# Kernel tuning notes

Measured on AMD Instinct MI355X. Metric: run time of the kernel, lower is better.

Reference implementation:

```python
import jax, jax.numpy as jnp
from jax import lax
import numpy as np

D_MODEL = 2048
BATCH = 1
SEQ = 8192
DEPTH = 4

GRID_W = 64
CTX_LEN = 256
EPS = 1e-6
N_MOD = 6
N_BRANCH = 4
BRANCH_W = D_MODEL // 4
A_HEADS = 8
A_KV_HEADS = 2
A_HEAD_DIM = BRANCH_W // A_HEADS
A_WINDOW = 128
A_BLOCK = 128
ROPE_THETA = 10000.0
B_HEADS = 8
B_HEAD_DIM = BRANCH_W // B_HEADS
NB_ROWS = 8
NB_COLS = 16
C_WIDTH = BRANCH_W
C_BLOCKS = 4
C_BLOCK_W = C_WIDTH // C_BLOCKS
C_CONV = 4
C_POW = 8.0
D_WIDTH = BRANCH_W
D_CONV = 3
FFN_HIDDEN = -(-(8 * D_MODEL) // (3 * 256)) * 256
COL_SIZES = (A_HEADS * A_HEAD_DIM, A_KV_HEADS * A_HEAD_DIM, A_KV_HEADS * A_HEAD_DIM,
             BRANCH_W, BRANCH_W, BRANCH_W,
             C_WIDTH, C_WIDTH,
             D_WIDTH, D_WIDTH, D_WIDTH,
             N_BRANCH * D_MODEL)
IN_COLS = sum(COL_SIZES)


F32 = jnp.float32


def _rmsnorm(x, g):
    x32 = x.astype(F32)
    y = x32 * lax.rsqrt(jnp.mean(x32 * x32, axis=-1, keepdims=True) + EPS)
    return y.astype(x.dtype) * g


def _modulate(xn, shift, scale):
    return xn * (1 + scale) + shift


def _split_cols(z):
    return jnp.split(z, np.cumsum(COL_SIZES)[:-1].tolist(), axis=-1)


def _heads(z, n, d):
    return z.reshape(z.shape[0], z.shape[1], n, d)


def _rope_1d(x, pos):
    half = x.shape[-1] // 2
    freqs = ROPE_THETA ** (-jnp.arange(half, dtype=F32) / half)
    ang = pos.astype(F32)[:, None] * freqs[None, :]
    cos = jnp.cos(ang)[None, :, None, :]
    sin = jnp.sin(ang)[None, :, None, :]
    x32 = x.astype(F32)
    x1, x2 = x32[..., :half], x32[..., half:]
    return jnp.concatenate([x1 * cos - x2 * sin, x1 * sin + x2 * cos], axis=-1).astype(x.dtype)


def _rope_2d(x, row, col):
    d = x.shape[-1] // 2
    return jnp.concatenate([_rope_1d(x[..., :d], row), _rope_1d(x[..., d:], col)], axis=-1)


def _dwconv(x, w, left):
    K, T = w.shape[0], x.shape[1]
    xp = jnp.pad(x, ((0, 0), (left, K - 1 - left), (0, 0)))
    out = xp[:, 0:T] * w[0]
    for j in range(1, K):
        out = out + xp[:, j:j + T] * w[j]
    return out


def _window_gqa(q, k, v, qc, kc, vc, sink, with_ctx):
    bsz, seq = q.shape[0], q.shape[1]
    nb = seq // A_BLOCK
    grp = A_HEADS // A_KV_HEADS
    scale = A_HEAD_DIM ** -0.5
    qb = q.reshape(bsz, nb, A_BLOCK, A_KV_HEADS, grp, A_HEAD_DIM)

    def band(t):
        tp = jnp.pad(t, ((0, 0), (A_BLOCK, A_BLOCK), (0, 0), (0, 0)))
        tp = tp.reshape(bsz, nb + 2, A_BLOCK, A_KV_HEADS, A_HEAD_DIM)
        return jnp.concatenate([tp[:, :-2], tp[:, 1:-1], tp[:, 2:]], axis=2)

    kb, vb = band(k), band(v)
    qpos = jnp.arange(seq).reshape(nb, A_BLOCK)
    kpos = (jnp.arange(nb) * A_BLOCK - A_BLOCK)[:, None] + jnp.arange(3 * A_BLOCK)[None, :]
    mask = ((jnp.abs(qpos[:, :, None] - kpos[:, None, :]) <= A_WINDOW)
            & (kpos >= 0)[:, None, :] & (kpos < seq)[:, None, :])
    s_loc = jnp.einsum('bnqhgd,bnkhd->bnhgqk', qb, kb).astype(F32) * scale
    s_loc = jnp.where(mask[None, :, None, None], s_loc, -jnp.inf)
    s_ctx = jnp.einsum('bnqhgd,blhd->bnhgql', qb, kc).astype(F32) * scale
    sink_g = sink.astype(F32).reshape(A_KV_HEADS, grp)
    s_sink = jnp.broadcast_to(sink_g[None, None, :, :, None, None], s_loc.shape[:-1] + (1,))
    p = jax.nn.softmax(jnp.concatenate([s_loc, s_ctx, s_sink], axis=-1), axis=-1).astype(v.dtype)
    nk, nc = 3 * A_BLOCK, kc.shape[1]
    o = (jnp.einsum('bnhgqk,bnkhd->bnqhgd', p[..., :nk], vb)
         + jnp.einsum('bnhgql,blhd->bnqhgd', p[..., nk:nk + nc], vc))
    o = o.reshape(bsz, seq, A_HEADS * A_HEAD_DIM)
    if not with_ctx:
        return o, None
    L = qc.shape[1]
    qcg = qc.reshape(bsz, L, A_KV_HEADS, grp, A_HEAD_DIM)
    sc = jnp.einsum('blhgd,bmhd->bhglm', qcg, kc).astype(F32) * scale
    sc_sink = jnp.broadcast_to(sink_g[None, :, :, None, None], sc.shape[:-1] + (1,))
    pc = jax.nn.softmax(jnp.concatenate([sc, sc_sink], axis=-1), axis=-1).astype(vc.dtype)
    oc = jnp.einsum('bhglm,bmhd->blhgd', pc[..., :L], vc).reshape(bsz, L, A_HEADS * A_HEAD_DIM)
    return o, oc


def _neighbourhood_attn(q, k, v, qc, kc, vc, rel_bias, with_ctx):
    bsz, seq = q.shape[0], q.shape[1]
    rows = seq // GRID_W
    wr = min(NB_ROWS, rows)
    scale = B_HEAD_DIM ** -0.5
    r = jnp.arange(rows)
    row_idx = jnp.clip(r - wr // 2, 0, rows - wr)[:, None] + jnp.arange(wr)[None, :]
    cq = jnp.arange(GRID_W)
    cstart = jnp.clip(cq - NB_COLS // 2, 0, GRID_W - NB_COLS)
    col_ok = (cq[None, :] >= cstart[:, None]) & (cq[None, :] < cstart[:, None] + NB_COLS)
    dr = row_idx - r[:, None] + NB_ROWS - 1
    dc = jnp.clip(cq[None, :] - cq[:, None] + NB_COLS - 1, 0, 2 * NB_COLS - 2)
    bias = rel_bias.astype(F32)[:, dr[:, None, :, None], dc[None, :, None, :]]
    q5 = q.reshape(bsz, rows, GRID_W, B_HEADS, B_HEAD_DIM)

    def gather_rows(t):
        return t.reshape(bsz, rows, GRID_W, B_HEADS, B_HEAD_DIM)[:, row_idx]

    k6, v6 = gather_rows(k), gather_rows(v)
    s_loc = jnp.einsum('brqhd,brikhd->bhrqik', q5, k6).astype(F32) * scale + bias[None]
    s_loc = jnp.where(col_ok[:, None, :], s_loc, -jnp.inf).reshape(bsz, B_HEADS, rows, GRID_W, wr * GRID_W)
    s_ctx = jnp.einsum('brqhd,blhd->bhrql', q5, kc).astype(F32) * scale
    p = jax.nn.softmax(jnp.concatenate([s_loc, s_ctx], axis=-1), axis=-1).astype(v.dtype)
    nk = wr * GRID_W
    p_loc = p[..., :nk].reshape(bsz, B_HEADS, rows, GRID_W, wr, GRID_W)
    o = (jnp.einsum('bhrqik,brikhd->brqhd', p_loc, v6)
         + jnp.einsum('bhrql,blhd->brqhd', p[..., nk:], vc))
    o = o.reshape(bsz, seq, B_HEADS * B_HEAD_DIM)
    if not with_ctx:
        return o, None
    L = qc.shape[1]
    sc = jnp.einsum('blhd,bmhd->bhlm', qc, kc).astype(F32) * scale
    pc = jax.nn.softmax(sc, axis=-1).astype(vc.dtype)
    oc = jnp.einsum('bhlm,bmhd->blhd', pc, vc).reshape(bsz, L, B_HEADS * B_HEAD_DIM)
    return o, oc


def _rglru_gates(u, w_a, b_a, w_x, b_x, lam):
    bsz, T, _ = u.shape
    u32 = u.astype(F32)
    ub = u32.reshape(bsz, T, C_BLOCKS, C_BLOCK_W)
    r = jax.nn.sigmoid(jnp.einsum('btnc,ncd->btnd', ub, w_a.astype(F32)).reshape(bsz, T, C_WIDTH) + b_a.astype(F32))
    i = jax.nn.sigmoid(jnp.einsum('btnc,ncd->btnd', ub, w_x.astype(F32)).reshape(bsz, T, C_WIDTH) + b_x.astype(F32))
    log_a = -C_POW * r * jax.nn.softplus(-lam.astype(F32))
    return jnp.exp(log_a), jnp.sqrt(-jnp.expm1(2.0 * log_a)) * (i * u32)


def _linear_scan(a, b, h0, reverse):
    def combine(e1, e2):
        return e1[0] * e2[0], e2[0] * e1[1] + e2[1]
    acum, bcum = lax.associative_scan(combine, (a, b), axis=1, reverse=reverse)
    return acum * h0[:, None, :] + bcum


def _rglru_bidir(xr, xrc, conv_w, conv_b, w_a, b_a, w_x, b_x, lam, with_ctx):
    u = _dwconv(xr, conv_w, C_CONV // 2) + conv_b
    uc = _dwconv(xrc, conv_w, C_CONV // 2) + conv_b
    lat, ctxs = [], []
    for d in range(2):
        rev = d == 1
        ac, bc = _rglru_gates(uc, w_a[d], b_a[d], w_x[d], b_x[d], lam[d])
        sc = _linear_scan(ac, bc, jnp.zeros_like(bc[:, 0]), rev)
        h0 = sc[:, 0] if rev else sc[:, -1]
        a, b = _rglru_gates(u, w_a[d], b_a[d], w_x[d], b_x[d], lam[d])
        lat.append(_linear_scan(a, b, h0, rev))
        ctxs.append(sc)
    h_lat = (lat[0] + lat[1]).astype(xr.dtype)
    h_ctx = (ctxs[0] + ctxs[1]).astype(xrc.dtype) if with_ctx else None
    return h_lat, h_ctx


def _merge(branches, gate_logits, b_gate, w_branch, w_out):
    g = jax.nn.sigmoid(gate_logits.reshape(gate_logits.shape[:-1] + (N_BRANCH, D_MODEL)) + b_gate)
    merged = g[..., 0, :] * (branches[0] @ w_branch[0])
    for k in range(1, N_BRANCH):
        merged = merged + g[..., k, :] * (branches[k] @ w_branch[k])
    return merged @ w_out


def _token_mixers(h, hc, row, col, w_in, b_gate, a_sink, nb_bias, c_conv_w, c_conv_b,
                  c_w_a, c_b_a, c_w_x, c_b_x, c_lam, d_conv_w, w_branch, w_out, with_ctx):
    qa, ka, va, qb, kb, vb, xr, gr, xd, bd, cd, gt = _split_cols(h @ w_in)
    qac, kac, vac, qbc, kbc, vbc, xrc, grc, xdc, bdc, cdc, gtc = _split_cols(hc @ w_in)
    ya, yac = _window_gqa(_rope_2d(_heads(qa, A_HEADS, A_HEAD_DIM), row, col),
                          _rope_2d(_heads(ka, A_KV_HEADS, A_HEAD_DIM), row, col),
                          _heads(va, A_KV_HEADS, A_HEAD_DIM),
                          _heads(qac, A_HEADS, A_HEAD_DIM), _heads(kac, A_KV_HEADS, A_HEAD_DIM),
                          _heads(vac, A_KV_HEADS, A_HEAD_DIM), a_sink, with_ctx)
    yb, ybc = _neighbourhood_attn(_heads(qb, B_HEADS, B_HEAD_DIM), _heads(kb, B_HEADS, B_HEAD_DIM),
                                  _heads(vb, B_HEADS, B_HEAD_DIM), _heads(qbc, B_HEADS, B_HEAD_DIM),
                                  _heads(kbc, B_HEADS, B_HEAD_DIM), _heads(vbc, B_HEADS, B_HEAD_DIM),
                                  nb_bias, with_ctx)
    hr, hrc = _rglru_bidir(xr, xrc, c_conv_w, c_conv_b, c_w_a, c_b_a, c_w_x, c_b_x, c_lam, with_ctx)
    yr = hr * jax.nn.gelu(gr)
    yd = bd * _dwconv(cd * xd, d_conv_w, D_CONV // 2)
    y = _merge([ya, yb, yr, yd], gt, b_gate, w_branch, w_out)
    if not with_ctx:
        return y, None
    yrc = hrc * jax.nn.gelu(grc)
    ydc = bdc * _dwconv(cdc * xdc, d_conv_w, D_CONV // 2)
    yc = _merge([yac, ybc, yrc, ydc], gtc, b_gate, w_branch, w_out)
    return y, yc


def _swiglu(h, w_ffn_in, w_ffn_out):
    g, u = jnp.split(h @ w_ffn_in, 2, axis=-1)
    return (jax.nn.silu(g) * u) @ w_ffn_out


def setup_inputs(seed: int = 0) -> dict:
    key = jax.random.key(seed)
    ks = jax.random.split(key, 26)
    n = jax.random.normal
    D = D_MODEL
    lam_u = jax.random.uniform(ks[16], (DEPTH, 2, C_WIDTH), F32, 0.9, 0.999)
    lam_s = lam_u ** (1.0 / C_POW)
    return {
        "x": n(ks[0], (BATCH, SEQ, D), F32),
        "c": n(ks[1], (BATCH, D), F32),
# ... rest of the reference not shown
```

## Files before the change

kernel.hip:

```cpp
#include <hip/hip_runtime.h>
#include <cstdio>
#include <cstdint>
namespace pg8 {
#define PG8_LAS __attribute__((address_space(3)))
typedef unsigned short bf16_t;
typedef short bf16x8 __attribute__((ext_vector_type(8)));
typedef float f32x4 __attribute__((ext_vector_type(4)));
typedef unsigned u32x4 __attribute__((ext_vector_type(4)));
constexpr int BM = 256, BK = 64, HALF = 128, HTB = HALF * BK * 2  , STAGE_BYTES = 8 * HTB, NXCD = 8, WGM = 8;

__host__ __device__ __forceinline__ int lds_byte(int r, int c) { const int st = (r >> 4) * 2 + (c >> 5), rr = r & 15, cc = c & 31, ob = rr * 64 + cc * 2; return st * 1024 + (ob ^ (((ob >> 9) & 1) << 5)); }
__host__ __device__ __forceinline__ void stage_rc(int b, int& R, int& C) { const int st = b / 1024, sb = b % 1024, swz = sb ^ (((sb >> 9) & 1) << 5); R = (st >> 1) * 16 + swz / 64; C = (st & 1) * 32 + (swz % 64) / 2; }
__host__ __device__ __forceinline__ int perm32(int rho) { const int n = rho >> 4, i = rho & 15; return 8 * (i >> 2) + 4 * n + (i & 3); }

struct Unit { int pm, pn, ko; };
struct Gemm { const bf16_t* A; const bf16_t* Bt; int M, N, K, ld; };

struct StaticOrder {
    int nM, nN, nwg, G, c;
    __host__ __device__ void init(int M, int N, int G_, int c_) { nM = M / BM; nN = N / BM; nwg = nM * nN; G = G_; c = c_; }
    __host__ __device__ bool next(int i, Unit& u) const {
        const long L = (long)i * G + c; if (L >= nwg) return false;
        int wgid = (int)L; { const int q = nwg / NXCD, r = nwg % NXCD, xcd = wgid % NXCD, off = wgid / NXCD; wgid = (xcd < r ? xcd * (q + 1) : r * (q + 1) + (xcd - r) * q) + off; }
        const int nig = WGM * nN, gid = wgid / nig, fm = gid * WGM, gsz = (nM - fm) < WGM ? (nM - fm) : WGM;
// ... 49 lines not shown
                            else        { v0 = p0 * s0 + v0 * c0; v1 = p1 * s1 + v1 * c1; }
                        }
                        u32x4 w; w.x = cvt_pk_bf16(v0[0], v0[1]); w.y = cvt_pk_bf16(v0[2], v0[3]); w.z = cvt_pk_bf16(v1[0], v1[1]); w.w = cvt_pk_bf16(v1[2], v1[3]);
                        *(u32x4*)(rowp + bj * HALF) = w; } }
        }
    }
};

struct EpiMerge {
    static constexpr bool PERM = true, AFTER_DRAIN = false, HAS_MID = true;
    const bf16_t* G; bf16_t* O;
    __device__ __forceinline__ void mid(f32x4 (&acc)[2][2][4][2], const Unit& u, int seg, int wr, int wc, int fr, int fq) const {
        int row0 = u.pm * BM + wr * 64 + fr; asm volatile("" : "+v"(row0));
        const int col0 = u.pn * BM + wc * 32 + 8 * fq;
#pragma unroll
        for (int ai = 0; ai < 2; ++ai)
#pragma unroll
            for (int m = 0; m < 4; ++m) { const bf16_t* rowp = G + (size_t)(row0 + ai * HALF + m * 16) * 8192 + col0 + seg * 2048;
#pragma unroll
                for (int bj = 0; bj < 2; ++bj) { const u32x4 ga = *(const u32x4*)(rowp + bj * HALF), gb = *(const u32x4*)(rowp + 2048 + bj * HALF);
#pragma unroll
                    for (int e = 0; e < 4; ++e) { const unsigned a = ga[e], b = gb[e];
                        const float a0 = fmaxf(__uint_as_float(a << 16), 1e-30f), a1 = fmaxf(__uint_as_float(a & 0xffff0000u), 1e-30f);
                        const float b0 = fmaxf(__uint_as_float(b << 16), 1e-30f), b1 = fmaxf(__uint_as_float(b & 0xffff0000u), 1e-30f);
                        acc[ai][bj][m][e >> 1][(e & 1) * 2]     *= a0 * __builtin_amdgcn_rcpf(b0);
                        acc[ai][bj][m][e >> 1][(e & 1) * 2 + 1] *= a1 * __builtin_amdgcn_rcpf(b1); } }
                asm volatile("" ::: "memory"); }
    }
    __device__ __forceinline__ void operator()(const f32x4 (&acc)[2][2][4][2], const Unit& u, int wr, int wc, int fr, int fq) const {
        const int row0 = u.pm * BM + wr * 64 + fr, col0 = u.pn * BM + wc * 32 + 8 * fq;
#pragma unroll
        for (int ai = 0; ai < 2; ++ai)
#pragma unroll
            for (int m = 0; m < 4; ++m) { const size_t r = (size_t)(row0 + ai * HALF + m * 16); const bf16_t* gp = G + r * 8192 + col0 + 3 * 2048; bf16_t* op = O + r * 2048 + col0;
#pragma unroll
                for (int bj = 0; bj < 2; ++bj) { const u32x4 g = *(const u32x4*)(gp + bj * HALF); float gv[8];
#pragma unroll
                    for (int e = 0; e < 4; ++e) { gv[2 * e] = fmaxf(__uint_as_float(g[e] << 16), 1e-30f); gv[2 * e + 1] = fmaxf(__uint_as_float(g[e] & 0xffff0000u), 1e-30f); }
                    const f32x4 v0 = acc[ai][bj][m][0], v1 = acc[ai][bj][m][1];
                    u32x4 w; w.x = cvt_pk_bf16(v0[0] * gv[0], v0[1] * gv[1]); w.y = cvt_pk_bf16(v0[2] * gv[2], v0[3] * gv[3]); w.z = cvt_pk_bf16(v1[0] * gv[4], v1[1] * gv[5]); w.w = cvt_pk_bf16(v1[2] * gv[6], v1[3] * gv[7]);
                    *(u32x4*)(op + bj * HALF) = w; }
                asm volatile("" ::: "memory"); }
    }
};

struct EpiResid {
    static constexpr bool PERM = false, AFTER_DRAIN = false, HAS_MID = false;
    float* xl; float* xc; const float* gate_l; const float* gate_c;
    __device__ __forceinline__ void operator()(const f32x4 (&acc)[2][2][4][2], const Unit& u, int wr, int wc, int fr, int fq) const {
        const int row0 = u.pm * BM + wr * 64 + fr, col0 = u.pn * BM + wc * 32 + 4 * fq;
        const bool lat = u.pm < 32;
        float* X = lat ? xl : (xc - (size_t)8192 * 2048); const float* gate = lat ? gate_l : gate_c;
        f32x4 gv[2][2];
#pragma unroll
        for (int bj = 0; bj < 2; ++bj)
#pragma unroll
            for (int n = 0; n < 2; ++n) gv[bj][n] = *(const f32x4*)(gate + col0 + bj * HALF + n * 16);
#pragma unroll
        for (int ai = 0; ai < 2; ++ai)
#pragma unroll
            for (int m = 0; m < 4; ++m) { float* rowp = X + (size_t)(row0 + ai * HALF + m * 16) * 2048 + col0;
#pragma unroll
                for (int bj = 0; bj < 2; ++bj)
#pragma unroll
                    for (int n = 0; n < 2; ++n) { f32x4* q = (f32x4*)(rowp + bj * HALF + n * 16); *q = *q + gv[bj][n] * acc[ai][bj][m][n]; }
                if (m & 1) asm volatile("" ::: "memory"); }
    }
};

struct EpiSwiglu {
    static constexpr bool PERM = true, AFTER_DRAIN = false, HAS_MID = false;
    bf16_t* O;
    __device__ __forceinline__ void operator()(const f32x4 (&acc)[2][2][4][2], const Unit& u, int wr, int wc, int fr, int fq) const {
        const int row0 = u.pm * BM + wr * 64 + fr, col0 = u.pn * HALF + wc * 32 + 8 * fq;
#pragma unroll
        for (int ai = 0; ai < 2; ++ai)
#pragma unroll
            for (int m = 0; m < 4; ++m) { bf16_t* op = O + (size_t)(row0 + ai * HALF + m * 16) * 5632 + col0; float o[8];
#pragma unroll
                for (int n = 0; n < 2; ++n)
#pragma unroll
// ... 292 lines not shown
__device__ __forceinline__ void transpose_item(const float* W, int ldw, int k0, int n0, bf16* dst, int ldt, LAS float* scr, int lane) {
    { f32x4 v[8]; const int c4 = lane & 7;
#pragma unroll
      for (int i = 0; i < 8; ++i) v[i] = *(const f32x4*)(W + (size_t)(k0 + 8 * i + (lane >> 3)) * ldw + n0 + 4 * c4);
#pragma unroll
      for (int i = 0; i < 8; ++i) { LAS float* d = scr + (8 * i + (lane >> 3)) * 33 + 4 * c4; d[0] = v[i][0]; d[1] = v[i][1]; d[2] = v[i][2]; d[3] = v[i][3]; } }
    LDS_WAIT(); asm volatile("" ::: "memory");
    const int c = lane & 7;
#pragma unroll
    for (int j = 0; j < 4; ++j) { const int n = (lane >> 3) + 8 * j; const LAS float* s = scr + (8 * c) * 33 + n;
        v4u o; o.x = pk2(s[0 * 33], s[1 * 33]); o.y = pk2(s[2 * 33], s[3 * 33]); o.z = pk2(s[4 * 33], s[5 * 33]); o.w = pk2(s[6 * 33], s[7 * 33]);
        *(GAS v4u*)(dst + (size_t)n * ldt + 8 * c) = o; }
    LDS_WAIT(); asm volatile("" ::: "memory");
}

__device__ __forceinline__ void convert_layer(Frame& F, int l, int gw, int ngw) {
    LAS float* scr = (LAS float*)(F.lds + F.wave * 16384);
    constexpr int I_IN = (DM / 64) * (INC / 32), I_BR = 4 * (BW / 64) * (DM / 32), I_OUT = (DM / 64) * (DM / 32), I_F1 = (DM / 64) * (F2 / 32), I_F2 = (FHID / 64) * (DM / 32);
    constexpr int PER_L = I_IN + I_BR + I_OUT + I_F1 + I_F2;
    unsigned char* wl = F.ws + WS_W + (size_t)l * WL_STRIDE;
    for (int it = gw; it < PER_L; it += ngw) {
        int r = it;
        if (r < I_IN) { const int nblk = INC / 32, kb = r / nblk, nb = r % nblk;
            transpose_item(F.ka->in[I_WIN] + (size_t)l * DM * INC, INC, 64 * kb, 32 * nb, (bf16*)(wl + WL_IN) + (size_t)(32 * nb) * DM + 64 * kb, DM, scr, F.lane); continue; }
        r -= I_IN;
        if (r < I_BR) { const int per = (BW / 64) * (DM / 32), k = r / per, rr = r % per, nblk = DM / 32, kb = rr / nblk, nb = rr % nblk;
            transpose_item(F.ka->in[I_WBR] + (size_t)(l * 4 + k) * BW * DM, DM, 64 * kb, 32 * nb, (bf16*)(wl + WL_BR) + (size_t)(32 * nb) * DM + k * BW + 64 * kb, DM, scr, F.lane); continue; }
        r -= I_BR;
        if (r < I_OUT) { const int nblk = DM / 32, kb = r / nblk, nb = r % nblk;
            transpose_item(F.ka->in[I_WOUT] + (size_t)l * DM * DM, DM, 64 * kb, 32 * nb, (bf16*)(wl + WL_OUT) + (size_t)(32 * nb) * DM + 64 * kb, DM, scr, F.lane); continue; }
        r -= I_OUT;
        if (r < I_F1) { const int nblk = F2 / 32, kb = r / nblk, nb = r % nblk; const int n0 = 32 * nb;
            const int j = n0 < FHID ? n0 : n0 - FHID; const int drow = (j >> 7) * 256 + (n0 < FHID ? 0 : 128) + (j & 127);
            transpose_item(F.ka->in[I_WF1] + (size_t)l * DM * F2, F2, 64 * kb, n0, (bf16*)(wl + WL_F1) + (size_t)drow * DM + 64 * kb, DM, scr, F.lane); continue; }
        r -= I_F1;
        { const int nblk = DM / 32, kb = r / nblk, nb = r % nblk;
// ... 266 lines not shown
        for (int j = 0; j < 3; ++j) { const int rr = row + j - 1;
            if (rr >= lo && rr < hi) { const v4u cd = *(const v4u*)(Z + (size_t)rr * ZC + ZC_CD + c0), xd = *(const v4u*)(Z + (size_t)rr * ZC + ZC_XD + c0);
                const f32x4 w0 = *(const f32x4*)(w + j * 512 + c0), w1 = *(const f32x4*)(w + j * 512 + c0 + 4);
#pragma unroll
                for (int e = 0; e < 4; ++e) { acc[2 * e] += (e < 2 ? w0[2 * e] : w1[2 * e - 4]) * (bflo(cd[e]) * bflo(xd[e])); acc[2 * e + 1] += (e < 2 ? w0[2 * e + 1] : w1[2 * e - 3]) * (bfhi(cd[e]) * bfhi(xd[e])); } } }
        const v4u bd = *(const v4u*)(Z + (size_t)row * ZC + ZC_BD + c0);
        v4u o;
#pragma unroll
        for (int e = 0; e < 4; ++e) o[e] = pk2(acc[2 * e] * bflo(bd[e]), acc[2 * e + 1] * bfhi(bd[e]));
        *(v4u*)(BR + (size_t)row * DM + 1536 + c0) = o;
    }
}

__device__ __forceinline__ float gelu_tanh(float x) { const float z = 0.7978845608028654f * (x + 0.044715f * x * x * x); const float e = __expf(2.0f * z); return 0.5f * x * (1.0f + (1.0f - 2.0f * __builtin_amdgcn_rcpf(e + 1.0f))); }
constexpr int UB_PITCH = 1040;
constexpr int SC_U32 = 0, SC_UB = 65536, SC_CARRY = SC_UB + 32 * UB_PITCH;
__device__ __forceinline__ void scan_utile(Frame& F, int l, int row0, int lo, int hi) {
    const bf16* Z = (const bf16*)(F.ws + WS_Z);
    LAS float* U32 = (LAS float*)(F.lds + SC_U32); LAS unsigned char* Ub = F.lds + SC_UB;
    const int ch = F.tid;
    const float* cw = F.ka->in[I_CCONVW] + (size_t)l * 4 * 512; const float w0 = cw[ch], w1 = cw[512 + ch], w2 = cw[1024 + ch], w3 = cw[1536 + ch], cb = F.ka->in[I_CCONVB][l * 512 + ch];
    const bf16* xp = Z + ZC_XR + ch;
    float xv[35];
#pragma unroll
    for (int t = 0; t < 35; ++t) { const int rr = row0 - 2 + t; xv[t] = (rr >= lo && rr < hi) ? bf1(xp[(size_t)rr * ZC]) : 0.f; }
#pragma unroll
    for (int tt = 0; tt < 32; ++tt) { const float u = cb + w0 * xv[tt] + w1 * xv[tt + 1] + w2 * xv[tt + 2] + w3 * xv[tt + 3];
        U32[tt * 512 + ch] = u; *(LAS bf16*)(Ub + tt * UB_PITCH + ch * 2) = (bf16)f2bf(u); }
}
__device__ __forceinline__ void scan_gates(Frame& F, int l, int dir, int n, int g, const bf16x8 (&af)[8], f32x16& a, f32x16& b) {
    const int lane = F.lane, r = lane & 31, h = lane >> 5;
    const LAS float* U32 = (const LAS float*)(F.lds + SC_U32);
    const bf16* GWa = (const bf16*)(F.ws + WS_GW) + (size_t)((((l * 2 + dir) * 2 + 0) * 4 + n)) * 16384; const bf16* GWx = GWa + (size_t)4 * 16384;
    const bf16* wa = GWa + (size_t)(32 * g + r) * 128 + 8 * h; const bf16* wx = GWx + (size_t)(32 * g + r) * 128 + 8 * h;
    f32x16 pa, px;
#pragma unroll
    for (int i = 0; i < 16; ++i) { pa[i] = 0.f; px[i] = 0.f; }
    __builtin_amdgcn_sched_barrier(0);
#pragma unroll
    for (int kk = 0; kk < 8; ++kk) { pa = MFMA32(af[kk], *(const bf16x8*)(wa + 16 * kk), pa); px = MFMA32(af[kk], *(const bf16x8*)(wx + 16 * kk), px); }
    __builtin_amdgcn_sched_barrier(0);
    const int ch = n * 128 + 32 * g + r, pidx = (l * 2 + dir) * 512 + ch;
    const float ba = F.ka->in[I_CBA][pidx], bx = F.ka->in[I_CBX][pidx], lam = F.ka->in[I_CLAM][pidx];
    const float sp = log1pf(__expf(-lam));
#pragma unroll
    for (int i = 0; i < 16; ++i) { const int tt = crow(i, h);
        const float rr = sigm(pa[i] + ba), ii = sigm(px[i] + bx), la = -8.0f * rr * sp;
        const float av = __expf(la); a[i] = av; b[i] = __builtin_amdgcn_sqrtf(fmaxf(fmaf(-av, av, 1.0f), 0.f)) * (ii * U32[tt * 512 + ch]); }
    __builtin_amdgcn_sched_barrier(0);
}
struct TileComp { float fA[4], fB[4], sA[4], sB[4]; };
__device__ __forceinline__ void tile_comp(const f32x16& a, const f32x16& b, int h, bool bwd, TileComp& T) {
#pragma unroll
    for (int q = 0; q < 4; ++q) {
        const float a0 = a[4 * q], a1 = a[4 * q + 1], a2 = a[4 * q + 2], a3 = a[4 * q + 3], b0 = b[4 * q], b1 = b[4 * q + 1], b2 = b[4 * q + 2], b3 = b[4 * q + 3];
        const float GA = (a0 * a1) * (a2 * a3);
        const float GB = bwd ? ((b3 * a2 + b2) * a1 + b1) * a0 + b0 : ((b0 * a1 + b1) * a2 + b2) * a3 + b3;
        const float OA = __shfl_xor(GA, 32), OB = __shfl_xor(GB, 32);
        const bool mine_first = bwd ? (h == 1) : (h == 0);
        T.fA[q] = mine_first ? GA : OA; T.fB[q] = mine_first ? GB : OB; T.sA[q] = mine_first ? OA : GA; T.sB[q] = mine_first ? OB : GB;
    }
}
__device__ __forceinline__ void tile_total(const TileComp& T, bool bwd, float& P, float& S) {
    P = 1.f; S = 0.f;
#pragma unroll
    for (int qq = 0; qq < 4; ++qq) { const int q = bwd ? 3 - qq : qq; S = (S * T.fA[q] + T.fB[q]) * T.sA[q] + T.sB[q]; P = (P * T.fA[q]) * T.sA[q]; }
}
__device__ __forceinline__ void tile_scan(const f32x16& a, const f32x16& b, const TileComp& T, int h, bool bwd, float& hv, f32x16& y) {
    const bool mine_first = bwd ? (h == 1) : (h == 0);
#pragma unroll
    for (int qq = 0; qq < 4; ++qq) { const int q = bwd ? 3 - qq : qq;
        const float mid = T.fA[q] * hv + T.fB[q];
        float x = mine_first ? hv : mid;
#pragma unroll
        for (int ee = 0; ee < 4; ++ee) { const int e = bwd ? 3 - ee : ee; x = a[4 * q + e] * x + b[4 * q + e]; y[4 * q + e] += x; }
        hv = T.sA[q] * mid + T.sB[q];
    }
}
__device__ __forceinline__ void scan_pass1_item(Frame& F, int l, int c) {
    float* PS = (float*)(F.ws + WS_PS);
    float* PSS = PS + (size_t)2 * 132 * 512 * 2;
    LAS unsigned char* Ub = F.lds + SC_UB;
    const int row_c = 64 * c, lo = row_c < SEQ ? 0 : SEQ, hi = row_c < SEQ ? SEQ : MT;
    const int lane = F.lane, r = lane & 31, h = lane >> 5, n = F.wave & 3, gp = F.wave >> 2;
    float cP[2][2], cS[2][2];
#pragma unroll
    for (int sub = 0; sub < 2; ++sub) {
        scan_utile(F, l, row_c + 32 * sub, lo, hi);
        WG_BAR();
        bf16x8 af[8];
#pragma unroll
        for (int kk = 0; kk < 8; ++kk) af[kk] = *(const LAS bf16x8*)(Ub + r * UB_PITCH + (n * 128 + 16 * kk + 8 * h) * 2);
#pragma unroll
        for (int gl = 0; gl < 2; ++gl)
#pragma unroll
            for (int dir = 0; dir < 2; ++dir) {
                f32x16 a, b; scan_gates(F, l, dir, n, 2 * gp + gl, af, a, b);
                TileComp T; tile_comp(a, b, h, dir == 1, T);
                float P, S; tile_total(T, dir == 1, P, S);
                const int ch = n * 128 + 32 * (2 * gp + gl) + r;
                if (h == 0) *(float2*)(PSS + ((size_t)(dir * 264 + 2 * c + sub) * 512 + ch) * 2) = make_float2(P, S);
                if (sub == 0) { cP[gl][dir] = P; cS[gl][dir] = S; }
                else { float Pc, Sc;
                    if (dir == 0) { Pc = cP[gl][dir] * P; Sc = cS[gl][dir] * P + S; } else { Pc = P * cP[gl][dir]; Sc = S * cP[gl][dir] + cS[gl][dir]; }
                    if (h == 0) *(float2*)(PS + ((size_t)(dir * 132 + c) * 512 + ch) * 2) = make_float2(Pc, Sc); }
            }
        WG_BAR();
    }
}
template <class IdxFn> __device__ __forceinline__ float fold_ps(const float* PSd, int ch, int n, const IdxFn& idx) {
    float hv = 0.f;
    for (int k0 = 0; k0 < n; k0 += 48) { float2 t[48];
#pragma unroll
        for (int j = 0; j < 48; ++j) { const int k = (k0 + j < n) ? k0 + j : n - 1; t[j] = *(const float2*)(PSd + ((size_t)idx(k) * 512 + ch) * 2); }
#pragma unroll
        for (int j = 0; j < 48; ++j) if (k0 + j < n) hv = t[j].x * hv + t[j].y;
    }
    return hv;
}
struct IdxFwd { __device__ __forceinline__ int operator()(int k) const { return k < 4 ? 128 + k : k - 4; } };
struct IdxBwd { __device__ __forceinline__ int operator()(int k) const { return k < 4 ? 131 - k : 127 - (k - 4); } };
__device__ __forceinline__ void scan_pass2_item(Frame& F, int l, int c) {
    const bf16* Z = (const bf16*)(F.ws + WS_Z); bf16* BR = (bf16*)(F.ws + WS_BR);
    const float* PS = (const float*)(F.ws + WS_PS); const float* PSS = PS + (size_t)2 * 132 * 512 * 2;
    LAS unsigned char* Ub = F.lds + SC_UB; LAS float* CAR = (LAS float*)(F.lds + SC_CARRY);
    const int row_c = 64 * c, lo = row_c < SEQ ? 0 : SEQ, hi = row_c < SEQ ? SEQ : MT;
    const int lane = F.lane, r = lane & 31, h = lane >> 5, n = F.wave & 3, gp = F.wave >> 2;
    {
        const int ch = F.tid;
        const int nf = c >= 128 ? c - 128 : c + 4, nb = c >= 128 ? 131 - c : 4 + (127 - c);
        CAR[ch] = fold_ps(PS, ch, nf, IdxFwd());
        CAR[512 + ch] = fold_ps(PS + (size_t)132 * 512 * 2, ch, nb, IdxBwd());
    }
    float hvf[2], hvb0[2], hvb1[2];
#pragma unroll
    for (int sub = 0; sub < 2; ++sub) {
        scan_utile(F, l, row_c + 32 * sub, lo, hi);
        WG_BAR();
        if (sub == 0) {
#pragma unroll
            for (int gl = 0; gl < 2; ++gl) { const int ch = n * 128 + 32 * (2 * gp + gl) + r;
                hvf[gl] = CAR[ch]; hvb1[gl] = CAR[512 + ch];
                const float2 t = *(const float2*)(PSS + ((size_t)(1 * 264 + 2 * c + 1) * 512 + ch) * 2);
                hvb0[gl] = t.x * hvb1[gl] + t.y; }
        }
        bf16x8 af[8];
#pragma unroll
        for (int kk = 0; kk < 8; ++kk) af[kk] = *(const LAS bf16x8*)(Ub + r * UB_PITCH + (n * 128 + 16 * kk + 8 * h) * 2);
#pragma unroll
        for (int gl = 0; gl < 2; ++gl) {
            const int ch = n * 128 + 32 * (2 * gp + gl) + r;
            f32x16 y;
#pragma unroll
            for (int i = 0; i < 16; ++i) y[i] = 0.f;
            { f32x16 a, b; scan_gates(F, l, 0, n, 2 * gp + gl, af, a, b); TileComp T; tile_comp(a, b, h, false, T); tile_scan(a, b, T, h, false, hvf[gl], y); }
            { f32x16 a, b; scan_gates(F, l, 1, n, 2 * gp + gl, af, a, b); TileComp T; tile_comp(a, b, h, true, T); float hv = sub == 0 ? hvb0[gl] : hvb1[gl]; tile_scan(a, b, T, h, true, hv, y); }
            const size_t rb = (size_t)(row_c + 32 * sub);
            const bf16* zp = Z + (rb + 4 * h) * ZC + ZC_GR + ch; bf16* bp = BR + (rb + 4 * h) * DM + 1024 + ch;
#pragma unroll
            for (int q4 = 0; q4 < 4; ++q4) {
                __builtin_amdgcn_sched_barrier(0);
#pragma unroll
                for (int e = 0; e < 4; ++e) { const int i = 4 * q4 + e, tt = e + 8 * q4;
                    const float gr = bf1(zp[(size_t)tt * ZC]);
                    bp[(size_t)tt * DM] = (bf16)f2bf(y[i] * gelu_tanh(gr)); }
            }
            __builtin_amdgcn_sched_barrier(0);
        }
        WG_BAR();
    }
}

__global__ void __launch_bounds__(NWAVES * 64, 2) mk_fwd(Args args) {
    extern __shared__ __attribute__((aligned(16))) unsigned char lds[];
    Frame F;
    F.lds = (LAS unsigned char*)lds;
    F.MISC = (volatile LAS unsigned*)(F.lds + MISC_OFF);
    F.tid = threadIdx.x; F.lane = F.tid & 63; F.wave = __builtin_amdgcn_readfirstlane(F.tid >> 6);
    F.G = gridDim.x;
    F.ka = (const KAS Args*)__builtin_amdgcn_kernarg_segment_ptr();
    F.out = args.out; F.ws = args.ws;
    F.ctl = (gu32*)(F.ws + WS_CTL);
    for (int u = F.tid; u < (LDS_BYTES - LDSCTL_OFF) / 4; u += NWAVES * 64) ((LAS unsigned*)(F.lds + LDSCTL_OFF))[u] = 0u;
    __syncthreads();
#if MK_ONE_LAUNCH
    XcdBarrier bar = xcd_barrier_post((unsigned*)(F.ctl + CW_BAR), F.MISC + 8);
#define GRID_BAR() xcd_barrier(bar)
#else
#define GRID_BAR() do { } while (0)
#endif
    const int lo = args.ph_lo, hi = args.ph_hi;
    const bool split_conv = F.G >= 200;
#define IN(k) (lo <= (k) && (k) < hi)
#ifndef PHMASK
#define PHMASK 0x7ff
#endif
#define PHON(b) (((PHMASK) >> (b)) & 1)
#ifndef REPMASK
#define REPMASK 0
#endif
#define REPS(b) ((((REPMASK) >> (b)) & 1) ? 2 : 1)
#define FRESH() do { int t_ = threadIdx.x; asm volatile("" : "+v"(t_)); F.tid = t_; F.lane = t_ & 63; } while (0)
#define SEAM(k) do { if (IN(k) && IN((k) + 1)) GRID_BAR(); } while (0)

    for (int rep_ = 0; rep_ < REPS(0); ++rep_) { if (rep_) GRID_BAR(); if (PHON(0) && IN(0)) { FRESH(); p0_prologue(F, split_conv ? 1 : DEPTH); } }
    SEAM(0);
// ... 33 lines not shown
                for (int i2 = it; i2 < (k == 0 ? 256 : 264); i2 += F.G) attn_wg_item<false>(F, l, i2); }
            FRESH();
            for (int q_ = 0; q_ < ((SUBREP & 4) ? 2 : 1); ++q_)
            for (int k = 0; k < 2; ++k) { const int it = k == 0 ? (int)blockIdx.x : 256 + (F.G - 1 - (int)blockIdx.x); if (k == 1 && (last || it >= 264)) break;
                for (int i2 = it; i2 < (k == 0 ? 256 : 264); i2 += F.G) attn_wg_item<true>(F, l, i2); }
            FRESH(); for (int q_ = 0; q_ < ((SUBREP & 8) ? 2 : 1); ++q_) dconv_phase(F, l, last ? SEQ : MT);
        }
        }
        SEAM(pb + 2);

        for (int rep_ = 0; rep_ < REPS(4); ++rep_) { if (rep_) GRID_BAR();
        if (PHON(4) && IN(pb + 3)) {
            FRESH(); __syncthreads();
            const int nch = last ? 128 : 132;
            for (int c = blockIdx.x; c < nch; c += F.G) scan_pass2_item(F, l, c);
            if (split_conv && rep_ == 0 && l + 1 < DEPTH && (int)blockIdx.x >= 132) { FRESH(); convert_layer(F, l + 1, ((int)blockIdx.x - 132) * NWAVES + F.wave, (F.G - 132) * NWAVES); }
        }
        }
        SEAM(pb + 3);

        for (int rep_ = 0; rep_ < REPS(5); ++rep_) { if (rep_) GRID_BAR();
        if (PHON(5) && IN(pb + 4)) {
            __syncthreads();
            pg8::Gemm g{(const pg8::bf16_t*)(F.ws + WS_BR), (const pg8::bf16_t*)(wl + WL_BR), Mg, DM, DM, DM}; pg8::StaticOrder S; S.init(Mg, DM, F.G, (int)blockIdx.x);
            pg8::EpiMerge E{(const pg8::bf16_t*)(F.ws + WS_G), (pg8::bf16_t*)(F.ws + WS_MG)};
            pg8::gemm_phase<pg8::EpiMerge, pg8::StaticOrder, true, true>(F.lds, g, S, E);
        }
        }
        SEAM(pb + 4);

        for (int rep_ = 0; rep_ < REPS(6); ++rep_) { if (rep_) GRID_BAR();
        if (PHON(6) && IN(pb + 5)) {
            pg8::Gemm g{(const pg8::bf16_t*)(F.ws + WS_MG), (const pg8::bf16_t*)(wl + WL_OUT), SEQ, DM, DM, DM}; pg8::StaticOrder S; S.init(SEQ, DM, F.G, (int)blockIdx.x);
            pg8::EpiResid E{rep_ ? (float*)(F.ws + WS_END) : F.out, rep_ ? (float*)(F.ws + WS_END) + (size_t)SEQ * DM : (float*)(F.ws + WS_XC), modl + 2 * DM, modc + 2 * DM};
            pg8::gemm_phase<pg8::EpiResid, pg8::StaticOrder, true, true>(F.lds, g, S, E);
            if (!last) {
                pg8::Gemm gc{(const pg8::bf16_t*)(F.ws + WS_MG), (const pg8::bf16_t*)(wl + WL_OUT), MT, DM, 256, DM}; pg8::SplitKOrder SC{32, DM / 256, 8, 256, F.G, (int)blockIdx.x};
                pg8::EpiSlab EC{(float*)(F.ws + WS_SLAB), 256};
                pg8::gemm_phase<pg8::EpiSlab, pg8::SplitKOrder, true, true>(F.lds, gc, SC, EC);
            }
        }
// ... 61 lines not shown
```

Before: 6.249 ms.

## Batch epilogue loads, restructure RG-LRU scan to 64-row tiles with hoisted weights

The merge and residual GEMM epilogues now issue all global loads for a half-tile before any arithmetic or stores, so memory latency overlaps across loads. The RG-LRU scan passes process a full 64-row tile in one LDS staging step and drop the fp32 U buffer and the per-subtile prefix store. Gate weights are loaded into registers once per direction and reused across both subtiles, and the prefix fold batch shrinks from 48 to 32. Weight conversion gains range parameters and a hook after the merge GEMM, but with CONV_Q1=0 that hook does no work. The changes raise register pressure and LDS use per tile in exchange for fewer barriers and reloads.

```diff
diff --git a/kernel.hip b/kernel.hip
--- a/kernel.hip
+++ b/kernel.hip
@@ -87,33 +87,43 @@
         int row0 = u.pm * BM + wr * 64 + fr; asm volatile("" : "+v"(row0));
         const int col0 = u.pn * BM + wc * 32 + 8 * fq;
 #pragma unroll
-        for (int ai = 0; ai < 2; ++ai)
+        for (int ai = 0; ai < 2; ++ai) {
+            u32x4 ga[4][2], gb[4][2];
 #pragma unroll
             for (int m = 0; m < 4; ++m) { const bf16_t* rowp = G + (size_t)(row0 + ai * HALF + m * 16) * 8192 + col0 + seg * 2048;
 #pragma unroll
-                for (int bj = 0; bj < 2; ++bj) { const u32x4 ga = *(const u32x4*)(rowp + bj * HALF), gb = *(const u32x4*)(rowp + 2048 + bj * HALF);
-#pragma unroll
-                    for (int e = 0; e < 4; ++e) { const unsigned a = ga[e], b = gb[e];
+                for (int bj = 0; bj < 2; ++bj) { ga[m][bj] = *(const u32x4*)(rowp + bj * HALF); gb[m][bj] = *(const u32x4*)(rowp + 2048 + bj * HALF); } }
+#pragma unroll
+            for (int m = 0; m < 4; ++m)
+#pragma unroll
+                for (int bj = 0; bj < 2; ++bj)
+#pragma unroll
+                    for (int e = 0; e < 4; ++e) { const unsigned a = ga[m][bj][e], b = gb[m][bj][e];
                         const float a0 = fmaxf(__uint_as_float(a << 16), 1e-30f), a1 = fmaxf(__uint_as_float(a & 0xffff0000u), 1e-30f);
                         const float b0 = fmaxf(__uint_as_float(b << 16), 1e-30f), b1 = fmaxf(__uint_as_float(b & 0xffff0000u), 1e-30f);
                         acc[ai][bj][m][e >> 1][(e & 1) * 2]     *= a0 * __builtin_amdgcn_rcpf(b0);
-                        acc[ai][bj][m][e >> 1][(e & 1) * 2 + 1] *= a1 * __builtin_amdgcn_rcpf(b1); } }
-                asm volatile("" ::: "memory"); }
+                        acc[ai][bj][m][e >> 1][(e & 1) * 2 + 1] *= a1 * __builtin_amdgcn_rcpf(b1); }
+            asm volatile("" ::: "memory"); }
     }
     __device__ __forceinline__ void operator()(const f32x4 (&acc)[2][2][4][2], const Unit& u, int wr, int wc, int fr, int fq) const {
         const int row0 = u.pm * BM + wr * 64 + fr, col0 = u.pn * BM + wc * 32 + 8 * fq;
 #pragma unroll
-        for (int ai = 0; ai < 2; ++ai)
-#pragma unroll
-            for (int m = 0; m < 4; ++m) { const size_t r = (size_t)(row0 + ai * HALF + m * 16); const bf16_t* gp = G + r * 8192 + col0 + 3 * 2048; bf16_t* op = O + r * 2048 + col0;
-#pragma unroll
-                for (int bj = 0; bj < 2; ++bj) { const u32x4 g = *(const u32x4*)(gp + bj * HALF); float gv[8];
+        for (int ai = 0; ai < 2; ++ai) {
+            u32x4 gq[4][2];
+#pragma unroll
+            for (int m = 0; m < 4; ++m)
+#pragma unroll
+                for (int bj = 0; bj < 2; ++bj) gq[m][bj] = *(const u32x4*)(G + (size_t)(row0 + ai * HALF + m * 16) * 8192 + col0 + 3 * 2048 + bj * HALF);
+#pragma unroll
+            for (int m = 0; m < 4; ++m) { bf16_t* op = O + (size_t)(row0 + ai * HALF + m * 16) * 2048 + col0;
+#pragma unroll
+                for (int bj = 0; bj < 2; ++bj) { const u32x4 g = gq[m][bj]; float gv[8];
 #pragma unroll
                     for (int e = 0; e < 4; ++e) { gv[2 * e] = fmaxf(__uint_as_float(g[e] << 16), 1e-30f); gv[2 * e + 1] = fmaxf(__uint_as_float(g[e] & 0xffff0000u), 1e-30f); }
                     const f32x4 v0 = acc[ai][bj][m][0], v1 = acc[ai][bj][m][1];
                     u32x4 w; w.x = cvt_pk_bf16(v0[0] * gv[0], v0[1] * gv[1]); w.y = cvt_pk_bf16(v0[2] * gv[2], v0[3] * gv[3]); w.z = cvt_pk_bf16(v1[0] * gv[4], v1[1] * gv[5]); w.w = cvt_pk_bf16(v1[2] * gv[6], v1[3] * gv[7]);
-                    *(u32x4*)(op + bj * HALF) = w; }
-                asm volatile("" ::: "memory"); }
+                    *(u32x4*)(op + bj * HALF) = w; } }
+            asm volatile("" ::: "memory"); }
     }
 };
 
@@ -130,14 +140,21 @@
 #pragma unroll
             for (int n = 0; n < 2; ++n) gv[bj][n] = *(const f32x4*)(gate + col0 + bj * HALF + n * 16);
 #pragma unroll
-        for (int ai = 0; ai < 2; ++ai)
-#pragma unroll
-            for (int m = 0; m < 4; ++m) { float* rowp = X + (size_t)(row0 + ai * HALF + m * 16) * 2048 + col0;
+        for (int ai = 0; ai < 2; ++ai) {
+            f32x4 xo[4][2][2];
+#pragma unroll
+            for (int m = 0; m < 4; ++m)
 #pragma unroll
                 for (int bj = 0; bj < 2; ++bj)
 #pragma unroll
-                    for (int n = 0; n < 2; ++n) { f32x4* q = (f32x4*)(rowp + bj * HALF + n * 16); *q = *q + gv[bj][n] * acc[ai][bj][m][n]; }
-                if (m & 1) asm volatile("" ::: "memory"); }
+                    for (int n = 0; n < 2; ++n) xo[m][bj][n] = *(const f32x4*)(X + (size_t)(row0 + ai * HALF + m * 16) * 2048 + col0 + bj * HALF + n * 16);
+#pragma unroll
+            for (int m = 0; m < 4; ++m)
+#pragma unroll
+                for (int bj = 0; bj < 2; ++bj)
+#pragma unroll
+                    for (int n = 0; n < 2; ++n) *(f32x4*)(X + (size_t)(row0 + ai * HALF + m * 16) * 2048 + col0 + bj * HALF + n * 16) = xo[m][bj][n] + gv[bj][n] * acc[ai][bj][m][n];
+            asm volatile("" ::: "memory"); }
     }
 };
 
@@ -460,12 +477,13 @@
     LDS_WAIT(); asm volatile("" ::: "memory");
 }
 
-__device__ __forceinline__ void convert_layer(Frame& F, int l, int gw, int ngw) {
+__device__ __forceinline__ void convert_layer(Frame& F, int l, int gw, int ngw, int it_lo = 0, int it_hi = 1 << 30) {
     LAS float* scr = (LAS float*)(F.lds + F.wave * 16384);
     constexpr int I_IN = (DM / 64) * (INC / 32), I_BR = 4 * (BW / 64) * (DM / 32), I_OUT = (DM / 64) * (DM / 32), I_F1 = (DM / 64) * (F2 / 32), I_F2 = (FHID / 64) * (DM / 32);
     constexpr int PER_L = I_IN + I_BR + I_OUT + I_F1 + I_F2;
     unsigned char* wl = F.ws + WS_W + (size_t)l * WL_STRIDE;
-    for (int it = gw; it < PER_L; it += ngw) {
+    if (it_hi > PER_L) it_hi = PER_L;
+    for (int it = it_lo + gw; it < it_hi; it += ngw) {
         int r = it;
         if (r < I_IN) { const int nblk = INC / 32, kb = r / nblk, nb = r % nblk;
             transpose_item(F.ka->in[I_WIN] + (size_t)l * DM * INC, INC, 64 * kb, 32 * nb, (bf16*)(wl + WL_IN) + (size_t)(32 * nb) * DM + 64 * kb, DM, scr, F.lane); continue; }
@@ -762,40 +780,43 @@
 
 __device__ __forceinline__ float gelu_tanh(float x) { const float z = 0.7978845608028654f * (x + 0.044715f * x * x * x); const float e = __expf(2.0f * z); return 0.5f * x * (1.0f + (1.0f - 2.0f * __builtin_amdgcn_rcpf(e + 1.0f))); }
 constexpr int UB_PITCH = 1040;
-constexpr int SC_U32 = 0, SC_UB = 65536, SC_CARRY = SC_UB + 32 * UB_PITCH;
-__device__ __forceinline__ void scan_utile(Frame& F, int l, int row0, int lo, int hi) {
-    const bf16* Z = (const bf16*)(F.ws + WS_Z);
-    LAS float* U32 = (LAS float*)(F.lds + SC_U32); LAS unsigned char* Ub = F.lds + SC_UB;
+constexpr int SC_UB = 0, SC_CARRY = 64 * UB_PITCH;
+__device__ __forceinline__ void scan_xload(Frame& F, int row_c, int lo, int hi, float (&xv)[67]) {
+    const bf16* xp = (const bf16*)(F.ws + WS_Z) + ZC_XR + F.tid;
+#pragma unroll
+    for (int t = 0; t < 67; ++t) { const int rr = row_c - 2 + t; xv[t] = (rr >= lo && rr < hi) ? bf1(xp[(size_t)rr * ZC]) : 0.f; }
+}
+__device__ __forceinline__ void scan_utile(Frame& F, int l, const float (&xv)[67]) {
+    LAS unsigned char* Ub = F.lds + SC_UB;
     const int ch = F.tid;
     const float* cw = F.ka->in[I_CCONVW] + (size_t)l * 4 * 512; const float w0 = cw[ch], w1 = cw[512 + ch], w2 = cw[1024 + ch], w3 = cw[1536 + ch], cb = F.ka->in[I_CCONVB][l * 512 + ch];
-    const bf16* xp = Z + ZC_XR + ch;
-    float xv[35];
-#pragma unroll
-    for (int t = 0; t < 35; ++t) { const int rr = row0 - 2 + t; xv[t] = (rr >= lo && rr < hi) ? bf1(xp[(size_t)rr * ZC]) : 0.f; }
-#pragma unroll
-    for (int tt = 0; tt < 32; ++tt) { const float u = cb + w0 * xv[tt] + w1 * xv[tt + 1] + w2 * xv[tt + 2] + w3 * xv[tt + 3];
-        U32[tt * 512 + ch] = u; *(LAS bf16*)(Ub + tt * UB_PITCH + ch * 2) = (bf16)f2bf(u); }
-}
-__device__ __forceinline__ void scan_gates(Frame& F, int l, int dir, int n, int g, const bf16x8 (&af)[8], f32x16& a, f32x16& b) {
+#pragma unroll
+    for (int tt = 0; tt < 64; ++tt) { const float u = cb + w0 * xv[tt] + w1 * xv[tt + 1] + w2 * xv[tt + 2] + w3 * xv[tt + 3];
+        *(LAS bf16*)(Ub + tt * UB_PITCH + ch * 2) = (bf16)f2bf(u); }
+}
+struct GateW { bf16x8 a[8], x[8]; float ba, bx, sp; };
+__device__ __forceinline__ void scan_loadw(Frame& F, int l, int dir, int n, int g, GateW& W) {
     const int lane = F.lane, r = lane & 31, h = lane >> 5;
-    const LAS float* U32 = (const LAS float*)(F.lds + SC_U32);
     const bf16* GWa = (const bf16*)(F.ws + WS_GW) + (size_t)((((l * 2 + dir) * 2 + 0) * 4 + n)) * 16384; const bf16* GWx = GWa + (size_t)4 * 16384;
     const bf16* wa = GWa + (size_t)(32 * g + r) * 128 + 8 * h; const bf16* wx = GWx + (size_t)(32 * g + r) * 128 + 8 * h;
+#pragma unroll
+    for (int kk = 0; kk < 8; ++kk) { W.a[kk] = *(const bf16x8*)(wa + 16 * kk); W.x[kk] = *(const bf16x8*)(wx + 16 * kk); }
+    const int pidx = (l * 2 + dir) * 512 + n * 128 + 32 * g + r;
+    W.ba = F.ka->in[I_CBA][pidx]; W.bx = F.ka->in[I_CBX][pidx]; W.sp = log1pf(__expf(-F.ka->in[I_CLAM][pidx]));
+}
+__device__ __forceinline__ void scan_gates(Frame& F, const GateW& W, int sub, int n, int ch, f32x16& a, f32x16& b) {
+    const int lane = F.lane, r = lane & 31, h = lane >> 5;
+    LAS unsigned char* Ub = F.lds + SC_UB + (32 * sub) * UB_PITCH;
     f32x16 pa, px;
 #pragma unroll
     for (int i = 0; i < 16; ++i) { pa[i] = 0.f; px[i] = 0.f; }
-    __builtin_amdgcn_sched_barrier(0);
-#pragma unroll
-    for (int kk = 0; kk < 8; ++kk) { pa = MFMA32(af[kk], *(const bf16x8*)(wa + 16 * kk), pa); px = MFMA32(af[kk], *(const bf16x8*)(wx + 16 * kk), px); }
-    __builtin_amdgcn_sched_barrier(0);
-    const int ch = n * 128 + 32 * g + r, pidx = (l * 2 + dir) * 512 + ch;
-    const float ba = F.ka->in[I_CBA][pidx], bx = F.ka->in[I_CBX][pidx], lam = F.ka->in[I_CLAM][pidx];
-    const float sp = log1pf(__expf(-lam));
+#pragma unroll
+    for (int kk = 0; kk < 8; ++kk) { const bf16x8 af = *(const LAS bf16x8*)(Ub + r * UB_PITCH + (n * 128 + 16 * kk + 8 * h) * 2); pa = MFMA32(af, W.a[kk], pa); px = MFMA32(af, W.x[kk], px); }
 #pragma unroll
     for (int i = 0; i < 16; ++i) { const int tt = crow(i, h);
-        const float rr = sigm(pa[i] + ba), ii = sigm(px[i] + bx), la = -8.0f * rr * sp;
-        const float av = __expf(la); a[i] = av; b[i] = __builtin_amdgcn_sqrtf(fmaxf(fmaf(-av, av, 1.0f), 0.f)) * (ii * U32[tt * 512 + ch]); }
-    __builtin_amdgcn_sched_barrier(0);
+        const float u = bf1(*(const LAS bf16*)(Ub + tt * UB_PITCH + ch * 2));
+        const float rr = sigm(pa[i] + W.ba), ii = sigm(px[i] + W.bx), la = -8.0f * rr * W.sp;
+        const float av = __expf(la); a[i] = av; b[i] = __builtin_amdgcn_sqrtf(fmaxf(fmaf(-av, av, 1.0f), 0.f)) * (ii * u); }
 }
 struct TileComp { float fA[4], fB[4], sA[4], sB[4]; };
 __device__ __forceinline__ void tile_comp(const f32x16& a, const f32x16& b, int h, bool bwd, TileComp& T) {
@@ -810,7 +831,6 @@
     }
 }
 __device__ __forceinline__ void tile_total(const TileComp& T, bool bwd, float& P, float& S) {
-    P = 1.f; S = 0.f;
 #pragma unroll
     for (int qq = 0; qq < 4; ++qq) { const int q = bwd ? 3 - qq : qq; S = (S * T.fA[q] + T.fB[q]) * T.sA[q] + T.sB[q]; P = (P * T.fA[q]) * T.sA[q]; }
 }
@@ -827,42 +847,33 @@
 }
 __device__ __forceinline__ void scan_pass1_item(Frame& F, int l, int c) {
     float* PS = (float*)(F.ws + WS_PS);
-    float* PSS = PS + (size_t)2 * 132 * 512 * 2;
-    LAS unsigned char* Ub = F.lds + SC_UB;
     const int row_c = 64 * c, lo = row_c < SEQ ? 0 : SEQ, hi = row_c < SEQ ? SEQ : MT;
     const int lane = F.lane, r = lane & 31, h = lane >> 5, n = F.wave & 3, gp = F.wave >> 2;
-    float cP[2][2], cS[2][2];
-#pragma unroll
-    for (int sub = 0; sub < 2; ++sub) {
-        scan_utile(F, l, row_c + 32 * sub, lo, hi);
-        WG_BAR();
-        bf16x8 af[8];
-#pragma unroll
-        for (int kk = 0; kk < 8; ++kk) af[kk] = *(const LAS bf16x8*)(Ub + r * UB_PITCH + (n * 128 + 16 * kk + 8 * h) * 2);
-#pragma unroll
-        for (int gl = 0; gl < 2; ++gl)
-#pragma unroll
-            for (int dir = 0; dir < 2; ++dir) {
-                f32x16 a, b; scan_gates(F, l, dir, n, 2 * gp + gl, af, a, b);
-                TileComp T; tile_comp(a, b, h, dir == 1, T);
-                float P, S; tile_total(T, dir == 1, P, S);
-                const int ch = n * 128 + 32 * (2 * gp + gl) + r;
-                if (h == 0) *(float2*)(PSS + ((size_t)(dir * 264 + 2 * c + sub) * 512 + ch) * 2) = make_float2(P, S);
-                if (sub == 0) { cP[gl][dir] = P; cS[gl][dir] = S; }
-                else { float Pc, Sc;
-                    if (dir == 0) { Pc = cP[gl][dir] * P; Sc = cS[gl][dir] * P + S; } else { Pc = P * cP[gl][dir]; Sc = S * cP[gl][dir] + cS[gl][dir]; }
-                    if (h == 0) *(float2*)(PS + ((size_t)(dir * 132 + c) * 512 + ch) * 2) = make_float2(Pc, Sc); }
-            }
-        WG_BAR();
-    }
+    { float xv[67]; scan_xload(F, row_c, lo, hi, xv); scan_utile(F, l, xv); }
+    WG_BAR();
+#pragma unroll 1
+    for (int gl = 0; gl < 2; ++gl)
+#pragma unroll
+        for (int dir = 0; dir < 2; ++dir) {
+            const int g = 2 * gp + gl, ch = n * 128 + 32 * g + r;
+            __builtin_amdgcn_sched_barrier(0);
+            GateW W; scan_loadw(F, l, dir, n, g, W);
+            float P = 1.f, S = 0.f;
+#pragma unroll
+            for (int si = 0; si < 2; ++si) { const int sub = dir == 0 ? si : 1 - si;
+                f32x16 a, b; scan_gates(F, W, sub, n, ch, a, b);
+                TileComp T; tile_comp(a, b, h, dir == 1, T); tile_total(T, dir == 1, P, S); }
+            if (h == 0) *(float2*)(PS + ((size_t)(dir * 132 + c) * 512 + ch) * 2) = make_float2(P, S);
+        }
+    WG_BAR();
 }
 template <class IdxFn> __device__ __forceinline__ float fold_ps(const float* PSd, int ch, int n, const IdxFn& idx) {
     float hv = 0.f;
-    for (int k0 = 0; k0 < n; k0 += 48) { float2 t[48];
-#pragma unroll
-        for (int j = 0; j < 48; ++j) { const int k = (k0 + j < n) ? k0 + j : n - 1; t[j] = *(const float2*)(PSd + ((size_t)idx(k) * 512 + ch) * 2); }
-#pragma unroll
-        for (int j = 0; j < 48; ++j) if (k0 + j < n) hv = t[j].x * hv + t[j].y;
+    for (int k0 = 0; k0 < n; k0 += 32) { float2 t[32];
+#pragma unroll
+        for (int j = 0; j < 32; ++j) { const int k = (k0 + j < n) ? k0 + j : n - 1; t[j] = *(const float2*)((const char*)PSd + (unsigned)((idx(k) * 512 + ch) * 8)); }
+#pragma unroll
+        for (int j = 0; j < 32; ++j) if (k0 + j < n) hv = t[j].x * hv + t[j].y;
     }
     return hv;
 }
@@ -870,53 +881,48 @@
 struct IdxBwd { __device__ __forceinline__ int operator()(int k) const { return k < 4 ? 131 - k : 127 - (k - 4); } };
 __device__ __forceinline__ void scan_pass2_item(Frame& F, int l, int c) {
     const bf16* Z = (const bf16*)(F.ws + WS_Z); bf16* BR = (bf16*)(F.ws + WS_BR);
-    const float* PS = (const float*)(F.ws + WS_PS); const float* PSS = PS + (size_t)2 * 132 * 512 * 2;
-    LAS unsigned char* Ub = F.lds + SC_UB; LAS float* CAR = (LAS float*)(F.lds + SC_CARRY);
+    const float* PS = (const float*)(F.ws + WS_PS);
+    LAS float* CAR = (LAS float*)(F.lds + SC_CARRY);
     const int row_c = 64 * c, lo = row_c < SEQ ? 0 : SEQ, hi = row_c < SEQ ? SEQ : MT;
     const int lane = F.lane, r = lane & 31, h = lane >> 5, n = F.wave & 3, gp = F.wave >> 2;
     {
-        const int ch = F.tid;
-        const int nf = c >= 128 ? c - 128 : c + 4, nb = c >= 128 ? 131 - c : 4 + (127 - c);
+        const int ch = F.tid, nf = c >= 128 ? c - 128 : c + 4, nb = c >= 128 ? 131 - c : 4 + (127 - c);
         CAR[ch] = fold_ps(PS, ch, nf, IdxFwd());
         CAR[512 + ch] = fold_ps(PS + (size_t)132 * 512 * 2, ch, nb, IdxBwd());
-    }
-    float hvf[2], hvb0[2], hvb1[2];
-#pragma unroll
-    for (int sub = 0; sub < 2; ++sub) {
-        scan_utile(F, l, row_c + 32 * sub, lo, hi);
-        WG_BAR();
-        if (sub == 0) {
-#pragma unroll
-            for (int gl = 0; gl < 2; ++gl) { const int ch = n * 128 + 32 * (2 * gp + gl) + r;
-                hvf[gl] = CAR[ch]; hvb1[gl] = CAR[512 + ch];
-                const float2 t = *(const float2*)(PSS + ((size_t)(1 * 264 + 2 * c + 1) * 512 + ch) * 2);
-                hvb0[gl] = t.x * hvb1[gl] + t.y; }
-        }
-        bf16x8 af[8];
-#pragma unroll
-        for (int kk = 0; kk < 8; ++kk) af[kk] = *(const LAS bf16x8*)(Ub + r * UB_PITCH + (n * 128 + 16 * kk + 8 * h) * 2);
-#pragma unroll
-        for (int gl = 0; gl < 2; ++gl) {
-            const int ch = n * 128 + 32 * (2 * gp + gl) + r;
-            f32x16 y;
-#pragma unroll
-            for (int i = 0; i < 16; ++i) y[i] = 0.f;
-            { f32x16 a, b; scan_gates(F, l, 0, n, 2 * gp + gl, af, a, b); TileComp T; tile_comp(a, b, h, false, T); tile_scan(a, b, T, h, false, hvf[gl], y); }
-            { f32x16 a, b; scan_gates(F, l, 1, n, 2 * gp + gl, af, a, b); TileComp T; tile_comp(a, b, h, true, T); float hv = sub == 0 ? hvb0[gl] : hvb1[gl]; tile_scan(a, b, T, h, true, hv, y); }
-            const size_t rb = (size_t)(row_c + 32 * sub);
-            const bf16* zp = Z + (rb + 4 * h) * ZC + ZC_GR + ch; bf16* bp = BR + (rb + 4 * h) * DM + 1024 + ch;
-#pragma unroll
-            for (int q4 = 0; q4 < 4; ++q4) {
-                __builtin_amdgcn_sched_barrier(0);
-#pragma unroll
-                for (int e = 0; e < 4; ++e) { const int i = 4 * q4 + e, tt = e + 8 * q4;
-                    const float gr = bf1(zp[(size_t)tt * ZC]);
-                    bp[(size_t)tt * DM] = (bf16)f2bf(y[i] * gelu_tanh(gr)); }
-            }
+        __builtin_amdgcn_sched_barrier(0);
+        float xv[67]; scan_xload(F, row_c, lo, hi, xv);
+        scan_utile(F, l, xv);
+    }
+    WG_BAR();
+#pragma unroll 1
+    for (int gl = 0; gl < 2; ++gl) {
+        const int g = 2 * gp + gl, ch = n * 128 + 32 * g + r;
+        const bf16* zp = Z + ((size_t)row_c + 4 * h) * ZC + ZC_GR + ch; bf16* bp = BR + ((size_t)row_c + 4 * h) * DM + 1024 + ch;
+        f32x16 y[2];
+#pragma unroll
+        for (int i = 0; i < 16; ++i) { y[0][i] = 0.f; y[1][i] = 0.f; }
+#pragma unroll
+        for (int dir = 0; dir < 2; ++dir) {
             __builtin_amdgcn_sched_barrier(0);
-        }
-        WG_BAR();
-    }
+            GateW W; scan_loadw(F, l, dir, n, g, W);
+            float hv = CAR[dir * 512 + ch];
+#pragma unroll
+            for (int si = 0; si < 2; ++si) { const int sub = dir == 0 ? si : 1 - si;
+                f32x16 a, b; scan_gates(F, W, sub, n, ch, a, b);
+                TileComp T; tile_comp(a, b, h, dir == 1, T); tile_scan(a, b, T, h, dir == 1, hv, y[sub]); }
+        }
+        __builtin_amdgcn_sched_barrier(0);
+#pragma unroll
+        for (int sub = 0; sub < 2; ++sub) {
+            bf16 grv[16];
+#pragma unroll
+            for (int i = 0; i < 16; ++i) grv[i] = zp[(size_t)(32 * sub + (i & 3) + 8 * (i >> 2)) * ZC];
+#pragma unroll
+            for (int i = 0; i < 16; ++i) bp[(size_t)(32 * sub + (i & 3) + 8 * (i >> 2)) * DM] = (bf16)f2bf(y[sub][i] * gelu_tanh(bf1(grv[i])));
+            __builtin_amdgcn_sched_barrier(0);
+        }
+    }
+    WG_BAR();
 }
 
 __global__ void __launch_bounds__(NWAVES * 64, 2) mk_fwd(Args args) {
@@ -938,6 +944,7 @@
 #define GRID_BAR() do { } while (0)
 #endif
     const int lo = args.ph_lo, hi = args.ph_hi;
+    constexpr int CONV_Q1 = 0;
     const bool split_conv = F.G >= 200;
 #define IN(k) (lo <= (k) && (k) < hi)
 #ifndef PHMASK
@@ -1001,7 +1008,7 @@
             FRESH(); __syncthreads();
             const int nch = last ? 128 : 132;
             for (int c = blockIdx.x; c < nch; c += F.G) scan_pass2_item(F, l, c);
-            if (split_conv && rep_ == 0 && l + 1 < DEPTH && (int)blockIdx.x >= 132) { FRESH(); convert_layer(F, l + 1, ((int)blockIdx.x - 132) * NWAVES + F.wave, (F.G - 132) * NWAVES); }
+            if (split_conv && rep_ == 0 && l + 1 < DEPTH && (int)blockIdx.x >= 132) { FRESH(); convert_layer(F, l + 1, ((int)blockIdx.x - 132) * NWAVES + F.wave, (F.G - 132) * NWAVES, CONV_Q1); }
         }
         }
         SEAM(pb + 3);
@@ -1012,6 +1019,7 @@
             pg8::Gemm g{(const pg8::bf16_t*)(F.ws + WS_BR), (const pg8::bf16_t*)(wl + WL_BR), Mg, DM, DM, DM}; pg8::StaticOrder S; S.init(Mg, DM, F.G, (int)blockIdx.x);
             pg8::EpiMerge E{(const pg8::bf16_t*)(F.ws + WS_G), (pg8::bf16_t*)(F.ws + WS_MG)};
             pg8::gemm_phase<pg8::EpiMerge, pg8::StaticOrder, true, true>(F.lds, g, S, E);
+            if (split_conv && rep_ == 0 && l + 1 < DEPTH && (int)blockIdx.x >= 8) { FRESH(); convert_layer(F, l + 1, ((int)blockIdx.x - 8) * NWAVES + F.wave, (F.G - 8) * NWAVES, 0, CONV_Q1); }
         }
         }
         SEAM(pb + 4);
```

Result: faster. 5.880 ms (-5.9%).
